# Kernel optimization log

Measured on AMD Instinct MI355X. Metric: run time of the kernel, lower is better.

The kernel has to match this reference:

```python
"""Hybrid decoder layer stack (parallel head groups, Hymba-style integration).

Each layer computes:
  h = RMSNorm(x)
  z = h @ W_in                  single combined projection, columns = [pool | q | k | v]
  A = causal multi-scale pooling mixer on the pool columns (4 channel groups, windows 2/4/8/16)
  B = causal dilated sliding-window attention (8 heads, partial rotary), each head mixing the
      (window, dilation) branches (128,1), (512,4), (2048,16) by their softmax denominators
  x = x + concat(A, B) @ W_out
  x = x + CrossAttn(RMSNorm(x), RMSNorm(mem))            4 heads over 256 memory tokens
  x = x + PEER(RMSNorm(x))                               product-key single-neuron experts
and a final RMSNorm.

Inputs: x (BATCH, SEQ, D_MODEL) f32, mem (BATCH, 256, D_MODEL) f32, positions (BATCH, SEQ) int32,
per-layer parameters stacked on a leading DEPTH axis.
Output: (BATCH, SEQ, D_MODEL).
"""
import jax, jax.numpy as jnp
from jax import lax

D_MODEL = 2048
BATCH = 4
SEQ = 4096
DEPTH = 1

MEM_LEN = 256
POOL_WIDTH = 1024
POOL_WINDOWS = (2, 4, 8, 16)
POOL_GROUPS = len(POOL_WINDOWS)
POOL_GROUP = POOL_WIDTH // POOL_GROUPS
ATTN_HEADS = 8
HEAD_DIM = 128
ATTN_WIDTH = ATTN_HEADS * HEAD_DIM
MIX_WIDTH = POOL_WIDTH + ATTN_WIDTH
IN_COLS = POOL_WIDTH + 3 * ATTN_WIDTH
DILATED_PAIRS = ((128, 1), (512, 4), (2048, 16))
BLOCK = 128
ROPE_THETA = 500000.0
ROPE_DIM = HEAD_DIM // 4
CROSS_HEADS = 4
CROSS_HEAD_DIM = 128
CROSS_WIDTH = CROSS_HEADS * CROSS_HEAD_DIM
PEER_KEYS = 128
PEER_EXPERTS = PEER_KEYS * PEER_KEYS
PEER_HEADS = 8
PEER_QUERY_DIM = 256
PEER_HALF = PEER_QUERY_DIM // 2
PEER_TOPK = 16
PEER_TOKEN_BLOCK = 128
EPS = 1e-6


def rmsnorm(x, g):
    xf = x.astype(jnp.float32)
    y = xf * lax.rsqrt(jnp.mean(xf * xf, axis=-1, keepdims=True) + EPS)
    return (y * g.astype(jnp.float32)).astype(x.dtype)


def rope_partial(t, positions):
    half = ROPE_DIM // 2
    inv = ROPE_THETA ** (-jnp.arange(0, ROPE_DIM, 2, dtype=jnp.float32) / ROPE_DIM)
    ang = positions.astype(jnp.float32)[..., None] * inv
    cos = jnp.cos(ang)[:, :, None, :]
    sin = jnp.sin(ang)[:, :, None, :]
    tr = t[..., :ROPE_DIM].astype(jnp.float32)
    x1, x2 = tr[..., :half], tr[..., half:]
    rot = jnp.concatenate([x1 * cos - x2 * sin, x2 * cos + x1 * sin], axis=-1)
    return jnp.concatenate([rot.astype(t.dtype), t[..., ROPE_DIM:]], axis=-1)


def causal_pool_mixer(p, w_pool, pool_scale):
    B, S, _ = p.shape
    pg = p.reshape(B, S, POOL_GROUPS, POOL_GROUP)
    c = jnp.cumsum(pg.astype(jnp.float32), axis=1)
    t = jnp.arange(S)
    pooled = []
    for g, w in enumerate(POOL_WINDOWS):
        cg = c[:, :, g]
        prev = jnp.pad(cg, ((0, 0), (w, 0), (0, 0)))[:, :S]
        cnt = jnp.minimum(t + 1, w).astype(jnp.float32)[None, :, None]
        pooled.append((cg - prev) / cnt)
    mixed = (jnp.stack(pooled, axis=2) - pg.astype(jnp.float32)).astype(p.dtype)
    y = jnp.einsum('bsgc,gce->bsge', mixed, w_pool) * pool_scale
    return y.reshape(B, S, POOL_WIDTH)


def dilated_branch(q, k, v, window, dilation):
    B, S, H, Dh = q.shape
    L = S // dilation
    w_sub = window // dilation
    nb = -(-L // BLOCK)
    Lp = nb * BLOCK

    def to_sub(t):
        t = t.reshape(B, L, dilation, H, Dh).transpose(0, 2, 3, 1, 4).reshape(B * dilation, H, L, Dh)
        t = jnp.pad(t, ((0, 0), (0, 0), (0, Lp - L), (0, 0)))
        return t.reshape(B * dilation, H, nb, BLOCK, Dh)

    def with_prev(t):
        prev = jnp.pad(t, ((0, 0), (0, 0), (1, 0), (0, 0), (0, 0)))[:, :, :nb]
        return jnp.concatenate([prev, t], axis=3)

    qs = to_sub(q)
    kk = with_prev(to_sub(k))
    vv = with_prev(to_sub(v))
    s = jnp.einsum('ghnqd,ghnkd->ghnqk', qs, kk).astype(jnp.float32)
    ql = jnp.arange(BLOCK)[:, None]
    kl = jnp.arange(2 * BLOCK)[None, :]
    dist = ql + BLOCK - kl
    key_idx = jnp.arange(nb)[:, None, None] * BLOCK - BLOCK + kl[None]
    mask = (dist >= 0) & (dist <= w_sub) & (key_idx >= 0)
    s = jnp.where(mask, s, -jnp.inf)
    m = jnp.max(s, axis=-1, keepdims=True)
    pe = jnp.exp(s - m)
    l = jnp.sum(pe, axis=-1, keepdims=True)
    o = jnp.einsum('ghnqk,ghnkd->ghnqd', pe, vv.astype(jnp.float32)) / l
    lse = (m + jnp.log(l))[..., 0]
    o = o.reshape(B, dilation, H, Lp, Dh)[:, :, :, :L].transpose(0, 3, 1, 2, 4).reshape(B, S, H, Dh)
    lse = lse.reshape(B, dilation, H, Lp)[..., :L].transpose(0, 3, 1, 2).reshape(B, S, H)
    return o, lse


def dilated_attention(q, k, v):
    outs, lses = [], []
    for window, dilation in DILATED_PAIRS:
        o, lse = dilated_branch(q, k, v, window, dilation)
        outs.append(o)
        lses.append(lse)
    wts = jax.nn.softmax(jnp.stack(lses, axis=-1), axis=-1)
    o = sum(wts[..., i, None] * outs[i] for i in range(len(outs)))
    return o.astype(q.dtype)


def memory_cross_attention(h, memn, w_cq, w_ck, w_cv, w_co):
    B, S, _ = h.shape
    M = memn.shape[1]
    q = (h @ w_cq).reshape(B, S, CROSS_HEADS, CROSS_HEAD_DIM) * (CROSS_HEAD_DIM ** -0.5)
    k = (memn @ w_ck).reshape(B, M, CROSS_HEADS, CROSS_HEAD_DIM)
    v = (memn @ w_cv).reshape(B, M, CROSS_HEADS, CROSS_HEAD_DIM)
    s = jnp.einsum('bshd,bmhd->bhsm', q, k).astype(jnp.float32)
    p = jax.nn.softmax(s, axis=-1).astype(v.dtype)
    o = jnp.einsum('bhsm,bmhd->bshd', p, v).reshape(B, S, CROSS_WIDTH)
    return o @ w_co


def peer_ffn(h, w_pq, sub_keys_1, sub_keys_2, w_u, w_v):
    B, S, D = h.shape
    T = B * S
    hf = h.reshape(T, D)
    q = (hf @ w_pq).reshape(T, PEER_HEADS, 2, PEER_HALF)
    s1 = jnp.einsum('thd,kd->thk', q[:, :, 0], sub_keys_1).astype(jnp.float32)
    s2 = jnp.einsum('thd,kd->thk', q[:, :, 1], sub_keys_2).astype(jnp.float32)
    v1, i1 = lax.top_k(s1, PEER_TOPK)
    v2, i2 = lax.top_k(s2, PEER_TOPK)
    cand = (v1[..., :, None] + v2[..., None, :]).reshape(T, PEER_HEADS, PEER_TOPK * PEER_TOPK)
    sc, ci = lax.top_k(cand, PEER_TOPK)
    e1 = jnp.take_along_axis(i1, ci // PEER_TOPK, axis=-1)
    e2 = jnp.take_along_axis(i2, ci % PEER_TOPK, axis=-1)
    experts = e1 * PEER_KEYS + e2
    gates = jax.nn.softmax(sc, axis=-1).astype(h.dtype)
    nblk = T // PEER_TOKEN_BLOCK
    idx = experts.reshape(nblk, PEER_TOKEN_BLOCK, PEER_HEADS * PEER_TOPK)
    gts = gates.reshape(nblk, PEER_TOKEN_BLOCK, PEER_HEADS * PEER_TOPK)

    def expert_block(args):
        hb, ib, gb = args
        u = jnp.take(w_u, ib, axis=0)
        a = jnp.einsum('td,tkd->tk', hb, u)
        c = gb * jax.nn.gelu(a)
        vv = jnp.take(w_v, ib, axis=0)
        return jnp.einsum('tk,tkd->td', c, vv)

    y = lax.map(expert_block, (hf.reshape(nblk, PEER_TOKEN_BLOCK, D), idx, gts))
    return y.reshape(B, S, D)


def setup_inputs(seed: int = 0) -> dict:
    key = jax.random.key(seed)
    ks = jax.random.split(key, 24)
    f32 = jnp.float32

    def nrm(k, shape, scale):
        return jax.random.normal(k, shape, f32) * scale

    def gain(k, shape):
        return 1.0 + 0.02 * jax.random.normal(k, shape, f32)

    offset = jax.random.randint(ks[2], (BATCH, 1), 0, 1024, dtype=jnp.int32)
    positions = offset + jnp.arange(SEQ, dtype=jnp.int32)[None, :]
    return {
        "x": nrm(ks[0], (BATCH, SEQ, D_MODEL), 1.0),
        "mem": nrm(ks[1], (BATCH, MEM_LEN, D_MODEL), 1.0),
        "positions": positions,
        "g_mix": gain(ks[3], (DEPTH, D_MODEL)),
        "w_in": nrm(ks[4], (DEPTH, D_MODEL, IN_COLS), D_MODEL ** -0.5),
        "w_pool": nrm(ks[5], (DEPTH, POOL_GROUPS, POOL_GROUP, POOL_GROUP), POOL_GROUP ** -0.5),
        "pool_scale": 1.0 + 0.1 * jax.random.normal(ks[6], (DEPTH, POOL_GROUPS, POOL_GROUP), f32),
        "w_out": nrm(ks[7], (DEPTH, MIX_WIDTH, D_MODEL), MIX_WIDTH ** -0.5),
        "g_cross": gain(ks[8], (DEPTH, D_MODEL)),
        "g_mem": gain(ks[9], (DEPTH, D_MODEL)),
        "w_cq": nrm(ks[10], (DEPTH, D_MODEL, CROSS_WIDTH), D_MODEL ** -0.5),
        "w_ck": nrm(ks[11], (DEPTH, D_MODEL, CROSS_WIDTH), D_MODEL ** -0.5),
        "w_cv": nrm(ks[12], (DEPTH, D_MODEL, CROSS_WIDTH), D_MODEL ** -0.5),
        "w_co": nrm(ks[13], (DEPTH, CROSS_WIDTH, D_MODEL), CROSS_WIDTH ** -0.5),
        "g_ffn": gain(ks[14], (DEPTH, D_MODEL)),
        "w_pq": nrm(ks[15], (DEPTH, D_MODEL, PEER_HEADS * PEER_QUERY_DIM), D_MODEL ** -0.5),
        "sub_keys_1": nrm(ks[16], (DEPTH, PEER_KEYS, PEER_HALF), PEER_HALF ** -0.5),
        "sub_keys_2": nrm(ks[17], (DEPTH, PEER_KEYS, PEER_HALF), PEER_HALF ** -0.5),
        "w_u": nrm(ks[18], (DEPTH, PEER_EXPERTS, D_MODEL), D_MODEL ** -0.5),
        "w_v": nrm(ks[19], (DEPTH, PEER_EXPERTS, D_MODEL), (PEER_HEADS * PEER_TOPK) ** -0.5),
        "g_final": gain(ks[20], (D_MODEL,)),
    }


def reference(x, mem, positions, g_mix, w_in, w_pool, pool_scale, w_out, g_cross, g_mem,
              w_cq, w_ck, w_cv, w_co, g_ffn, w_pq, sub_keys_1, sub_keys_2, w_u, w_v, g_final):
    B, S, _ = x.shape
    for i in range(DEPTH):
        h = rmsnorm(x, g_mix[i])
        z = h @ w_in[i]
        p = z[..., :POOL_WIDTH]
        q = z[..., POOL_WIDTH:POOL_WIDTH + ATTN_WIDTH].reshape(B, S, ATTN_HEADS, HEAD_DIM)
        k = z[..., POOL_WIDTH + ATTN_WIDTH:POOL_WIDTH + 2 * ATTN_WIDTH].reshape(B, S, ATTN_HEADS, HEAD_DIM)
        v = z[..., POOL_WIDTH + 2 * ATTN_WIDTH:].reshape(B, S, ATTN_HEADS, HEAD_DIM)
        pool_out = causal_pool_mixer(p, w_pool[i], pool_scale[i])
        q = rope_partial(q, positions) * (HEAD_DIM ** -0.5)
        k = rope_partial(k, positions)
        attn_out = dilated_attention(q, k, v).reshape(B, S, ATTN_WIDTH)
        x = x + jnp.concatenate([pool_out, attn_out], axis=-1) @ w_out[i]
        memn = rmsnorm(mem, g_mem[i])
        x = x + memory_cross_attention(rmsnorm(x, g_cross[i]), memn, w_cq[i], w_ck[i], w_cv[i], w_co[i])
        x = x + peer_ffn(rmsnorm(x, g_ffn[i]), w_pq[i], sub_keys_1[i], sub_keys_2[i], w_u[i], w_v[i])
    return rmsnorm(x, g_final)
```

## Files before the change

### kernel.hip

```cpp
#include <hip/hip_runtime.h>
#include <hip/hip_cooperative_groups.h>
#include <stdint.h>
#include <stdio.h>
namespace cg = cooperative_groups;

#ifndef ABL
#define ABL 0
#endif
#ifndef DUP_MASK
#define DUP_MASK 0
#endif
#ifndef MULTI_LAUNCH
#define MULTI_LAUNCH 0
#endif

#define DI __device__ __forceinline__
typedef unsigned short bfr;
using bf16x8 = __attribute__((ext_vector_type(8))) short;
using s16x4  = __attribute__((ext_vector_type(4))) short;
using f32x4  = __attribute__((ext_vector_type(4))) float;
using u32x4  = __attribute__((ext_vector_type(4))) unsigned;
using u32x2  = __attribute__((ext_vector_type(2))) unsigned;
using bf2    = __attribute__((ext_vector_type(2))) __bf16;
using f32x2  = __attribute__((ext_vector_type(2))) float;
using v6u    = __attribute__((ext_vector_type(6))) unsigned;
using v16f   = __attribute__((ext_vector_type(16))) float;
using v32f   = __attribute__((ext_vector_type(32))) float;

constexpr int T_TOK = 16384;
constexpr int NTHREADS = 512;
constexpr int SMEM_BYTES = 151552;
constexpr int NPHASE = 13;

struct Params {
  const float *x, *mem; const int* pos;
  const float *g_mix, *w_in, *w_pool, *pool_scale, *w_out, *g_cross, *g_mem, *w_cq, *w_ck, *w_cv, *w_co, *g_ffn, *w_pq,
              *sk1f, *sk2f, *w_u, *w_v, *g_final;
  float* out;
  bfr *wInT, *wPoolT, *wOutT, *wCqT, *wCkT, *wCvT, *wCoT, *wPqT, *sk1, *sk2;
  unsigned char *wU8, *wV8; float *su, *sv;
  bfr *hbuf, *memn, *kc, *vc;
  bfr *pbuf, *qbuf, *kbuf, *vbuf, *mixed, *ob; float* lse;
  float* xres; bfr *pq, *qc, *oc; int* idx; float* gates;
  unsigned* bar;
  float *rowss1, *rowss2; bfr* x2b;
};

DI unsigned pack2(float a, float b) { bf2 p; p[0] = (__bf16)a; p[1] = (__bf16)b; return __builtin_bit_cast(unsigned, p); }
DI float bflo(unsigned u) { return __uint_as_float(u << 16); }
DI float bfhi(unsigned u) { return __uint_as_float(u & 0xffff0000u); }
DI float wave_sum(float v) {
#pragma unroll
  for (int o = 32; o >= 1; o >>= 1) v += __shfl_xor(v, o);
  return v;
}
DI f32x4 mfma16(bf16x8 a, bf16x8 b, f32x4 c) { return __builtin_amdgcn_mfma_f32_16x16x32_bf16(a, b, c, 0, 0, 0); }
DI s16x4 tr_read(const char* p) {
  return __builtin_amdgcn_ds_read_tr16_b64_v4i16((s16x4 __attribute__((address_space(3)))*)(p));
}

DI void gemm_main(const bfr* __restrict__ A, int lda, const bfr* __restrict__ Bt, int ldb, int K, char* smem,
                  f32x4 (&acc)[4][4]) {
  const int tid = threadIdx.x, lane = tid & 63, wid = tid >> 6, wm = wid >> 1, wn = wid & 1, fr = lane & 15, fq = lane >> 4;
  const int lrow = tid >> 3, lc = tid & 7;
  const int sw = ((lc ^ (lrow & 7)) << 4);
  u32x4 ra[4], rb[2];
  const bfr* ga = A + (size_t)lrow * lda + lc * 8;
  const bfr* gb = Bt + (size_t)lrow * ldb + lc * 8;
#pragma unroll
  for (int m = 0; m < 4; ++m)
#pragma unroll
    for (int n = 0; n < 4; ++n) acc[m][n] = f32x4{0.f, 0.f, 0.f, 0.f};
  const int nk = K >> 6;
#pragma unroll
  for (int i = 0; i < 4; ++i) ra[i] = *(const u32x4*)(ga + (size_t)(64 * i) * lda);
#pragma unroll
  for (int i = 0; i < 2; ++i) rb[i] = *(const u32x4*)(gb + (size_t)(64 * i) * ldb);
  __syncthreads();
#pragma unroll
  for (int i = 0; i < 4; ++i) *(u32x4*)(smem + (lrow + 64 * i) * 128 + sw) = ra[i];
#pragma unroll
  for (int i = 0; i < 2; ++i) *(u32x4*)(smem + 32768 + (lrow + 64 * i) * 128 + sw) = rb[i];
  __syncthreads();
  for (int kt = 0; kt < nk; ++kt) {
    const char* cur = smem + (kt & 1) * 49152;
    char* nxt = smem + ((kt + 1) & 1) * 49152;
    const bool more = (kt + 1 < nk);
    if (more) {
#pragma unroll
      for (int i = 0; i < 4; ++i) ra[i] = *(const u32x4*)(ga + (size_t)(64 * i) * lda + (kt + 1) * 64);
#pragma unroll
      for (int i = 0; i < 2; ++i) rb[i] = *(const u32x4*)(gb + (size_t)(64 * i) * ldb + (kt + 1) * 64);
    }
#pragma unroll
    for (int kk = 0; kk < 2; ++kk) {
      bf16x8 af[4], bf[4];
      const int co = (((kk * 4 + fq) ^ (fr & 7)) << 4);
#pragma unroll
      for (int m = 0; m < 4; ++m) af[m] = *(const bf16x8*)(cur + (wm * 64 + m * 16 + fr) * 128 + co);
#pragma unroll
      for (int n = 0; n < 4; ++n) bf[n] = *(const bf16x8*)(cur + 32768 + (wn * 64 + n * 16 + fr) * 128 + co);
#pragma unroll
      for (int m = 0; m < 4; ++m)
#pragma unroll
        for (int n = 0; n < 4; ++n) acc[m][n] = mfma16(bf[n], af[m], acc[m][n]);
    }
    if (more) {
#pragma unroll
      for (int i = 0; i < 4; ++i) *(u32x4*)(nxt + (lrow + 64 * i) * 128 + sw) = ra[i];
#pragma unroll
      for (int i = 0; i < 2; ++i) *(u32x4*)(nxt + 32768 + (lrow + 64 * i) * 128 + sw) = rb[i];
    }
    __syncthreads();
  }
}

DI void tile_map(int id, int MT, int NT, int& mt, int& nt) {
  if ((NT & 7) == 0 && (MT & 31) == 0) {
    const int round = id >> 8, local = id & 255, xcd = local & 7, j = local >> 3, mtl = j & 3, ntl = j >> 2;
    const int MR = MT >> 5;
    const int mr = round % MR, nr = round / MR;
    mt = mr * 32 + xcd * 4 + mtl;
    nt = nr * 8 + ntl;
  } else {
    mt = id % MT;
    nt = id / MT;
  }
}


#define LAS __attribute__((address_space(3)))
namespace g8 {
constexpr int BM = 256, BK = 64, HALF = 128, HTB = HALF * BK * 2, NXCD = 8, WGM = 8;
DI int lds_byte(int r, int c) { const int st = (r >> 4) * 2 + (c >> 5), rr = r & 15, cc = c & 31, ob = rr * 64 + cc * 2; return st * 1024 + (ob ^ (((ob >> 9) & 1) << 5)); }
DI int perm32(int rho) { const int n = rho >> 4, i = rho & 15; return 8 * (i >> 2) + 4 * n + (i & 3); }
DI void stage_rc(int b, int& R, int& C) { const int st = b / 1024, sb = b % 1024, swz = sb ^ (((sb >> 9) & 1) << 5); R = (st >> 1) * 16 + swz / 64; C = (st & 1) * 32 + (swz % 64) / 2; }
struct Order {
  int nM, nN, nwg, G, c;
  DI void init(int M, int N, int G_, int c_) { nM = M / BM; nN = N / BM; nwg = nM * nN; G = G_; c = c_; }
  DI bool next(int i, int& pm, int& pn) const {
    const long L = (long)i * G + c; if (L >= nwg) return false;
    int wgid = (int)L; { const int q = nwg / NXCD, r = nwg % NXCD, xcd = wgid % NXCD, off = wgid / NXCD; wgid = (xcd < r ? xcd * (q + 1) : r * (q + 1) + (xcd - r) * q) + off; }
    const int nig = WGM * nN, gid = wgid / nig, fm = gid * WGM, gsz = (nM - fm) < WGM ? (nM - fm) : WGM;
    pm = fm + ((wgid % nig) % gsz); pn = (wgid % nig) / gsz; return true;
  }
};
}

template <class Epi>
DI void gemm8(LAS unsigned char* lds, const bfr* A, int lda, const bfr* Bt, int M, int N, int K, int G, int c, const Epi& E, int a_pn_bytes = 0) {
// ... 235 lines not shown
  for (int j = 0; j < 16; ++j) {
    const int hi = max(lst[j], key);
    key = min(lst[j], key);
    lst[j] = hi;
  }
}

template <int O, int N>
DI void bfly(float (&p)[64], int lane) {
  const bool up = (lane & O) != 0;
#pragma unroll
  for (int i = 0; i < N / 2; ++i) {
    const float keep = up ? p[i + N / 2] : p[i];
    const float send = up ? p[i] : p[i + N / 2];
    p[i] = keep + __shfl_xor(send, O);
  }
  if constexpr (O > 1) bfly<O / 2, N / 2>(p, lane);
}

DI void rms_rows2_to_bf16(const float* __restrict__ x0, const float* __restrict__ x1, const float* __restrict__ g,
                          bfr* __restrict__ o0, bfr* __restrict__ o1, int lane) {
  float4 v0[8], v1[8];
#pragma unroll
  for (int j = 0; j < 8; ++j) v0[j] = *(const float4*)(x0 + j * 256 + lane * 4);
#pragma unroll
  for (int j = 0; j < 8; ++j) v1[j] = *(const float4*)(x1 + j * 256 + lane * 4);
  float s0 = 0.f, s1 = 0.f;
#pragma unroll
  for (int j = 0; j < 8; ++j) {
    s0 += v0[j].x * v0[j].x + v0[j].y * v0[j].y + v0[j].z * v0[j].z + v0[j].w * v0[j].w;
    s1 += v1[j].x * v1[j].x + v1[j].y * v1[j].y + v1[j].z * v1[j].z + v1[j].w * v1[j].w;
  }
  s0 = wave_sum(s0);
  s1 = wave_sum(s1);
  const float r0 = rsqrtf(s0 * (1.f / 2048.f) + 1e-6f), r1 = rsqrtf(s1 * (1.f / 2048.f) + 1e-6f);
#pragma unroll
  for (int j = 0; j < 8; ++j) {
    const float4 gg = *(const float4*)(g + j * 256 + lane * 4);
    u32x2 a, c;
    a[0] = pack2(v0[j].x * r0 * gg.x, v0[j].y * r0 * gg.y); a[1] = pack2(v0[j].z * r0 * gg.z, v0[j].w * r0 * gg.w);
    c[0] = pack2(v1[j].x * r1 * gg.x, v1[j].y * r1 * gg.y); c[1] = pack2(v1[j].z * r1 * gg.z, v1[j].w * r1 * gg.w);
    *(u32x2*)(o0 + j * 256 + lane * 4) = a;
    *(u32x2*)(o1 + j * 256 + lane * 4) = c;
  }
}

DI void transpose_tile(const float* __restrict__ W, int K, int N, int k0, int n0, bfr* __restrict__ Wt, float* tile, const float* colscale, const float* rowscale) {
  __syncthreads();
  {
    const int r = threadIdx.x >> 4, c4 = threadIdx.x & 15;
#pragma unroll
    for (int i = 0; i < 2; ++i) {
      const int k = r + 32 * i;
      const float4 v = *(const float4*)(W + (size_t)(k0 + k) * N + n0 + c4 * 4);
      tile[k * 65 + c4 * 4 + 0] = v.x;
      tile[k * 65 + c4 * 4 + 1] = v.y;
      tile[k * 65 + c4 * 4 + 2] = v.z;
      tile[k * 65 + c4 * 4 + 3] = v.w;
    }
  }
  __syncthreads();
  {
    const int n = threadIdx.x >> 3, kc = threadIdx.x & 7;
    u32x4 o;
    const float csv = colscale ? colscale[n0 + n] : 1.0f;
#pragma unroll
    for (int j = 0; j < 4; ++j) {
      const float r0 = rowscale ? rowscale[k0 + kc * 8 + 2 * j] : 1.0f, r1 = rowscale ? rowscale[k0 + kc * 8 + 2 * j + 1] : 1.0f;
      o[j] = pack2(tile[(kc * 8 + 2 * j) * 65 + n] * csv * r0, tile[(kc * 8 + 2 * j + 1) * 65 + n] * csv * r1);
    }
    *(u32x4*)(Wt + (size_t)(n0 + n) * K + k0 + kc * 8) = o;
  }
}

DI void convert_f32_bf16(const float* __restrict__ src, bfr* __restrict__ dst, long n8) {
  for (long i = (long)blockIdx.x * NTHREADS + threadIdx.x; i < n8; i += (long)gridDim.x * NTHREADS) {
    const float4 a = *(const float4*)(src + i * 8);
    const float4 b = *(const float4*)(src + i * 8 + 4);
    u32x4 o;
    o[0] = pack2(a.x, a.y); o[1] = pack2(a.z, a.w); o[2] = pack2(b.x, b.y); o[3] = pack2(b.z, b.w);
    *(u32x4*)(dst + i * 8) = o;
  }
}

DI void transpose_strip(const float* __restrict__ W, int K, int N, int k0, int n0, bfr* __restrict__ Wt, float* tile,
                        const float* colscale, const float* rowscale) {
  const int tid = threadIdx.x;
  __syncthreads();
  {
    const int c4 = tid & 63, r = tid >> 6;
    float4 v[8];
#pragma unroll
    for (int i = 0; i < 8; ++i) v[i] = *(const float4*)(W + (size_t)(k0 + r + 8 * i) * N + n0 + c4 * 4);
#pragma unroll
    for (int i = 0; i < 8; ++i) {
      float* t = tile + (r + 8 * i) * 257 + c4 * 4;
      t[0] = v[i].x; t[1] = v[i].y; t[2] = v[i].z; t[3] = v[i].w;
    }
  }
  __syncthreads();
#pragma unroll
  for (int j = 0; j < 4; ++j) {
    const int task = tid + 512 * j, n = task >> 3, kc = task & 7;
    const float csv = colscale ? colscale[n0 + n] : 1.0f;
    u32x4 o;
#pragma unroll
    for (int e = 0; e < 4; ++e) {
      const int k = kc * 8 + 2 * e;
      const float r0 = rowscale ? rowscale[k0 + k] : 1.0f, r1 = rowscale ? rowscale[k0 + k + 1] : 1.0f;
      o[e] = pack2(tile[k * 257 + n] * csv * r0, tile[(k + 1) * 257 + n] * csv * r1);
    }
    *(u32x4*)(Wt + (size_t)(n0 + n) * K + k0 + kc * 8) = o;
  }
}

template <bool isv>
// ... 21 lines not shown
    if (lane == 0) scl[rr] = amax * (1.f / 6.0f);
    u32x4 o4;
#pragma unroll
    for (int c = 0; c < 4; ++c) {
      const float4 t0 = v[2 * c], t1 = v[2 * c + 1];
      unsigned w = 0;
      w = __builtin_amdgcn_cvt_scalef32_pk_fp4_f32(w, t0.x * inv, t0.y * inv, 1.0f, 0);
      w = __builtin_amdgcn_cvt_scalef32_pk_fp4_f32(w, t0.z * inv, t0.w * inv, 1.0f, 1);
      w = __builtin_amdgcn_cvt_scalef32_pk_fp4_f32(w, t1.x * inv, t1.y * inv, 1.0f, 2);
      w = __builtin_amdgcn_cvt_scalef32_pk_fp4_f32(w, t1.z * inv, t1.w * inv, 1.0f, 3);
      o4[c] = w;
    }
    *(u32x4*)(out8 + (size_t)rr * 1024 + lane * 16) = o4;
  };
  for (int rr = worker; rr < 16384; rr += 2 * nworkers) {
    const int rb = rr + nworkers;
    const bool hasb = rb < 16384;
    const float* s0 = tbl + (size_t)rr * 2048;
    const float* s1 = tbl + (size_t)(hasb ? rb : rr) * 2048;
    float4 va[8], vb[8];
#pragma unroll
    for (int j = 0; j < 2; ++j)
#pragma unroll
      for (int q = 0; q < 4; ++q) va[j * 4 + q] = *(const float4*)(s0 + j * 1024 + lane * 16 + q * 4);
#pragma unroll
    for (int j = 0; j < 2; ++j)
#pragma unroll
      for (int q = 0; q < 4; ++q) vb[j * 4 + q] = *(const float4*)(s1 + j * 1024 + lane * 16 + q * 4);
    finish(va, rr);
    if (hasb) finish(vb, rb);
  }
}

DI void phase_prep(const Params& p, char* smem) {
  const int lane = threadIdx.x & 63, wid = threadIdx.x >> 6;
  for (int r2 = blockIdx.x * 8 + wid; r2 < (T_TOK + 1024) / 2; r2 += gridDim.x * 8) {
    const int r = 2 * r2;
    if (r < T_TOK) rms_rows2_to_bf16(p.x + (size_t)r * 2048, p.x + (size_t)(r + 1) * 2048, p.g_mix, p.hbuf + (size_t)r * 2048, p.hbuf + (size_t)(r + 1) * 2048, lane);
    else rms_rows2_to_bf16(p.mem + (size_t)(r - T_TOK) * 2048, p.mem + (size_t)(r + 1 - T_TOK) * 2048, p.g_mem, p.memn + (size_t)(r - T_TOK) * 2048, p.memn + (size_t)(r + 1 - T_TOK) * 2048, lane);
  }
  float* tile = (float*)smem;
  for (int id0 = blockIdx.x; id0 < 1296; id0 += gridDim.x) {
    int id = id0;
    const float* W; bfr* Wt; int K, N; const float* cs = nullptr; const float* rsc = nullptr;
    if (id < 512) { W = p.w_in; Wt = p.wInT; K = 2048; N = 4096; }
    else if ((id -= 512) < 256) { W = p.w_out; Wt = p.wOutT; K = 2048; N = 2048; }
    else if ((id -= 256) < 256) { W = p.w_pq; Wt = p.wPqT; K = 2048; N = 2048; rsc = p.g_ffn; }
    else if ((id -= 256) < 64) { W = p.w_cq; Wt = p.wCqT; K = 2048; N = 512; rsc = p.g_cross; }
    else if ((id -= 64) < 64) { W = p.w_ck; Wt = p.wCkT; K = 2048; N = 512; }
    else if ((id -= 64) < 64) { W = p.w_cv; Wt = p.wCvT; K = 2048; N = 512; }
    else if ((id -= 64) < 64) { W = p.w_co; Wt = p.wCoT; K = 512; N = 2048; }
    else { id -= 64; const int g = id >> 2; id &= 3; W = p.w_pool + g * 65536; Wt = p.wPoolT + g * 65536; K = 256; N = 256; cs = p.pool_scale + g * 256; }
    const int ntn = N >> 8;
    const int kt = id / ntn, nt = id % ntn;
    transpose_strip(W, K, N, kt * 64, nt * 256, Wt, tile, cs, rsc);
  }
  for (int i = blockIdx.x * NTHREADS + threadIdx.x; i < T_TOK; i += gridDim.x * NTHREADS) { p.rowss1[i] = 0.f; p.rowss2[i] = 0.f; }
  convert_f32_bf16(p.sk1f, p.sk1, 128 * 128 / 8);
  convert_f32_bf16(p.sk2f, p.sk2, 128 * 128 / 8);
  quant_rows_fp4<true>(p, blockIdx.x * 8 + wid, gridDim.x * 8, lane);
}

DI void phase_inproj(const Params& p, char* smem) {
  auto epi = [&](const Acc8& acc0, int pm, int pn, int wr, int wc, int fr, int fq) {
    const int region = pn >> 2;
    if (region == 0) {
      G8_FOREACH8(acc0, pm, pn, wr, wc, fr, fq, ai, bj, m, row, col) {
        *(u32x4*)(p.pbuf + (size_t)row * 1024 + col) = pack8(acc0[ai][bj][m][0], acc0[ai][bj][m][1], 1.0f);
      }
    } else {
      bfr* dst = (region == 1) ? p.qbuf : (region == 2 ? p.kbuf : p.vbuf);
      const float scale = (region == 1) ? 0.08838834764831845f : 1.0f;
      const bool rope = (region != 3) && (wc == 0);
#pragma unroll
      for (int ai = 0; ai < 2; ++ai)
#pragma unroll
        for (int m = 0; m < 4; ++m) {
          const int row = 256 * pm + 128 * ai + 64 * wr + 16 * m + fr;
          const int b = row >> 12, t = row & 4095;
          float sn[8], cs[8];
          if (rope) {
            const float posf = (float)p.pos[row];
#pragma unroll
            for (int e = 0; e < 8; ++e) {
              const int j = (8 * fq + e) & 15;
              const float inv = exp2f(-(float)j * (18.931568569324174f / 16.0f));
              sincosf(posf * inv, &sn[e], &cs[e]);
            }
          }
#pragma unroll
          for (int bj = 0; bj < 2; ++bj) {
            const int h = (pn & 3) * 2 + bj;
            f32x4 v0 = acc0[ai][bj][m][0], v1 = acc0[ai][bj][m][1];
            if (rope) {
#pragma unroll
              for (int i = 0; i < 4; ++i) {
                const float o0 = __shfl_xor(v0[i], 32), o1 = __shfl_xor(v1[i], 32);
                v0[i] = (fq < 2) ? v0[i] * cs[i] - o0 * sn[i] : v0[i] * cs[i] + o0 * sn[i];
                v1[i] = (fq < 2) ? v1[i] * cs[4 + i] - o1 * sn[4 + i] : v1[i] * cs[4 + i] + o1 * sn[4 + i];
              }
            }
            bfr* drow = dst + ((size_t)((b * 8 + h) * 4096 + t)) * 128 + 32 * wc + 8 * fq;
            *(u32x4*)(drow) = pack8(v0, v1, scale);
          }
        }
    }
  };
  gemm8((LAS unsigned char*)smem, p.hbuf, 2048, p.wInT, T_TOK, 4096, 2048, gridDim.x, blockIdx.x, epi);
}

DI void phase_mix_attn(const Params& p, char* smem) {
  const int tid = threadIdx.x, lane = tid & 63, w = tid >> 6, fr = lane & 15, fq = lane >> 4;
  {
    char* sK = smem;
    char* sV = smem + 65536;
    u32x4 kr[8], vr[8];
    bf16x8 qn[4];
    auto decode = [&](int id, int& br, int& dl, int& bh, int& r, int& l0) {
      br = id >> 10;
      const int rem = id & 1023;
      dl = (br == 0) ? 1 : (br == 1 ? 4 : 16);
      const int nblk = 32 / dl;
      bh = rem >> 5;
      const int rn = rem & 31;
      r = rn / nblk;
      l0 = (rn % nblk) * 128;
    };
    auto issue = [&](int id) {
      int br, dl, bh, r, l0;
      decode(id, br, dl, bh, r, l0);
      const size_t base = (size_t)bh * 4096 * 128 + (size_t)r * 128;
      const bfr* Kb = p.kbuf + base;
      const bfr* Vb = p.vbuf + base;
      const int kvstride = dl * 128, key0 = l0 - 128;
#pragma unroll
      for (int i = 0; i < 8; ++i) {
        const int e = tid + i * 512, key = e >> 4, c = e & 15, lk = key0 + key;
        const int lkc = lk < 0 ? 0 : lk;
        const unsigned msk = lk < 0 ? 0u : 0xffffffffu;
        kr[i] = *(const u32x4*)(Kb + (long)lkc * kvstride + c * 8);
        vr[i] = *(const u32x4*)(Vb + (long)lkc * kvstride + c * 8);
        kr[i] &= u32x4{msk, msk, msk, msk};
        vr[i] &= u32x4{msk, msk, msk, msk};
      }
      const bfr* qrow = p.qbuf + base + (long)(l0 + w * 16 + fr) * kvstride;
#pragma unroll
      for (int kk = 0; kk < 4; ++kk) qn[kk] = *(const bf16x8*)(qrow + kk * 32 + fq * 8);
    };
    const bool remap = (gridDim.x == 256);
    const int nround = remap ? 12 : (3072 + (int)gridDim.x - 1) / (int)gridDim.x;
    auto item_of = [&](int k) -> int {
      if (!remap) return k * (int)gridDim.x + (int)blockIdx.x;
      const int xcd = blockIdx.x & 7, slot = blockIdx.x >> 3;
      const int bh = (k / 3) * 8 + xcd, br = k % 3;
      return (br * 32 + bh) * 32 + slot;
    };
    if (item_of(0) < 3072) issue(item_of(0));
    for (int k = 0; k < nround; ++k) {
      const int id = item_of(k);
      if (id >= 3072) break;
      __syncthreads();
#pragma unroll
      for (int i = 0; i < 8; ++i) {
        const int e = tid + i * 512, key = e >> 4, c = e & 15;
        *(u32x4*)(sK + key * 256 + ((c ^ (key & 15)) << 4)) = kr[i];
        *(u32x4*)(sV + key * 288 + c * 16) = vr[i];
      }
      bf16x8 qf[4];
#pragma unroll
      for (int kk = 0; kk < 4; ++kk) qf[kk] = qn[kk];
      __syncthreads();
      const int nid = (k + 1 < nround) ? item_of(k + 1) : 3072;
      if (nid < 3072) issue(nid);
      int br, dl, bh, r, l0;
      decode(id, br, dl, bh, r, l0);
      float mx, l;
      const int b = bh >> 3, h = bh & 7;
      const int tt = b * 4096 + (l0 + w * 16 + fr) * dl + r;
      bfr* obase = p.ob + (size_t)br * T_TOK * 1024 + h * 128;
      const int tq0 = b * 4096 + r, lw = l0 + w * 16;
      attn_compute<true>(qf, l0, l0 - 128, smem,
                         [&](int q) { return obase + (size_t)(tq0 + (lw + q) * dl) * 1024; }, mx, l);
      if (fq == 0) p.lse[(size_t)br * T_TOK * 8 + (size_t)tt * 8 + h] = mx + __builtin_amdgcn_logf(l);
    }
  }
  for (int id = 3072 + blockIdx.x; id < 3072 + 256; id += gridDim.x) {
    {
      const int ci = id - 3072;
      const int sub = tid >> 7, cgp = tid & 127;
// ... 31 lines not shown
      }
    }
  }
}

DI void phase_pool_combine(const Params& p, char* smem) {
  const int tid = threadIdx.x;
  {
    auto epi = [&](const Acc8& acc0, int pm, int pn, int wr, int wc, int fr, int fq) {
      G8_FOREACH8(acc0, pm, pn, wr, wc, fr, fq, ai, bj, m, row, col) {
        *(u32x4*)(p.hbuf + (size_t)row * 2048 + col) = pack8(acc0[ai][bj][m][0], acc0[ai][bj][m][1], 1.0f);
      }
    };
    gemm8((LAS unsigned char*)smem, p.mixed, 1024, p.wPoolT, T_TOK, 1024, 256, gridDim.x, blockIdx.x, epi, 512);
  }
  for (long i = (long)blockIdx.x * NTHREADS + tid; i < (long)T_TOK * 8 * 16; i += (long)gridDim.x * NTHREADS) {
    const int dc = (int)(i & 15), h = (int)((i >> 4) & 7);
    const long tt = i >> 7;
    const float l0 = p.lse[tt * 8 + h], l1 = p.lse[(size_t)T_TOK * 8 + tt * 8 + h], l2 = p.lse[(size_t)2 * T_TOK * 8 + tt * 8 + h];
    const float mx = fmaxf(l0, fmaxf(l1, l2));
    float w0 = __builtin_amdgcn_exp2f(l0 - mx), w1 = __builtin_amdgcn_exp2f(l1 - mx), w2 = __builtin_amdgcn_exp2f(l2 - mx);
    const float inv = 1.f / (w0 + w1 + w2);
    w0 *= inv; w1 *= inv; w2 *= inv;
    if (ABL == 3) { w0 = 0.f; w1 = 0.f; w2 = 0.f; }
    const size_t off = (size_t)tt * 1024 + h * 128 + dc * 8;
    const u32x4 a = *(const u32x4*)(p.ob + off);
    const u32x4 b = *(const u32x4*)(p.ob + (size_t)T_TOK * 1024 + off);
    const u32x4 c = *(const u32x4*)(p.ob + (size_t)2 * T_TOK * 1024 + off);
    u32x4 o;
#pragma unroll
    for (int e = 0; e < 4; ++e)
      o[e] = pack2(w0 * bflo(a[e]) + w1 * bflo(b[e]) + w2 * bflo(c[e]), w0 * bfhi(a[e]) + w1 * bfhi(b[e]) + w2 * bfhi(c[e]));
    *(u32x4*)(p.hbuf + (size_t)tt * 2048 + 1024 + h * 128 + dc * 8) = o;
  }
}

template <bool RESID_BF16>
DI void phase_gemm_resid(const bfr* A, int lda, const bfr* Bt, int K, const void* resid, bfr* xb, float* rowss, char* smem) {
  auto epi = [&](const Acc8& acc0, int pm, int pn, int wr, int wc, int fr, int fq) {
#pragma unroll
    for (int ai = 0; ai < 2; ++ai)
#pragma unroll
      for (int m = 0; m < 4; ++m) {
        const int row = 256 * pm + 128 * ai + 64 * wr + 16 * m + fr;
        float ss = 0.f;
#pragma unroll
        for (int bj = 0; bj < 2; ++bj) {
// ... 376 lines not shown
    }
    float ss = 0.f;
#pragma unroll
    for (int i = 0; i < 16; ++i) { ys[i] += hs[i]; ss += ys[i][0] * ys[i][0] + ys[i][1] * ys[i][1]; }
    float ye[32];
#pragma unroll
    for (int i = 0; i < 16; ++i) {
      ye[2 * i] = flag4 ? ys[i][1] : ys[i][0];
      ye[2 * i + 1] = flag4 ? ys[i][0] : ys[i][1];
    }
    ss = wave_sum(ss);
    const float rs = rsqrtf(ss * (1.f / 2048.f) + 1e-6f);
#pragma unroll
    for (int j = 0; j < 2; ++j)
#pragma unroll
      for (int q = 0; q < 4; ++q) {
        const float4 gq = *(const float4*)(p.g_final + j * 1024 + lane * 16 + q * 4);
        const int b0 = j * 16 + q * 4;
        float4 o;
        o.x = ye[b0] * rs * gq.x; o.y = ye[b0 + 1] * rs * gq.y; o.z = ye[b0 + 2] * rs * gq.z; o.w = ye[b0 + 3] * rs * gq.w;
        *(float4*)(p.out + (size_t)tok * 2048 + j * 1024 + lane * 16 + q * 4) = o;
      }
  }
}

DI void grid_barrier(unsigned* ctr, unsigned& epoch) {
  asm volatile("s_waitcnt vmcnt(0)" ::: "memory");
  __syncthreads();
  if (threadIdx.x == 0) {
    __builtin_amdgcn_fence(__ATOMIC_RELEASE, "agent");
    asm volatile("s_waitcnt vmcnt(0)" ::: "memory");
    __hip_atomic_fetch_add(ctr, 1u, __ATOMIC_RELAXED, __HIP_MEMORY_SCOPE_AGENT);
    const unsigned target = (epoch + 1u) * gridDim.x;
    unsigned spins = 0;
    while (__hip_atomic_load(ctr, __ATOMIC_RELAXED, __HIP_MEMORY_SCOPE_AGENT) < target) {
      __builtin_amdgcn_s_sleep(1);
      if (++spins > (1u << 24)) break;
    }
    __builtin_amdgcn_fence(__ATOMIC_ACQUIRE, "agent");
    asm volatile("s_waitcnt vmcnt(0)" ::: "memory");
  }
  __syncthreads();
  epoch += 1u;
}

#define XB_TMO      128
#define XB_XCNT(j)  (256  + 64 * (j))
#define XB_XSUB(j)  (1280 + 64 * (j))
#define XB_XGEN(j)  (2304 + 64 * (j))
#define XB_TOP      3328
#define XB_TOPGEN   3392
#define XCD_BAR_WORDS 3456
#define XB_SPIN_CAP (1u << 20)
DI unsigned xb_ld(unsigned* p)              { return __hip_atomic_load(p, __ATOMIC_RELAXED, __HIP_MEMORY_SCOPE_AGENT); }
DI unsigned xb_add(unsigned* p, unsigned v) { return __hip_atomic_fetch_add(p, v, __ATOMIC_RELAXED, __HIP_MEMORY_SCOPE_AGENT); }
DI unsigned xb_xcc_id() { return (unsigned)__builtin_amdgcn_s_getreg((3 << 11) | 20) & 0xFu; }
#define XB_SPIN(cond, bar) do { unsigned _sp = 0; while (cond) { __builtin_amdgcn_s_sleep(1); \
    if ((++_sp & 255u) == 0u) { if (xb_ld(&(bar)[XB_TMO])) break; if (_sp > XB_SPIN_CAP) { atomicAdd(&(bar)[XB_TMO], 1u); break; } } } } while (0)
struct XcdBarrier { unsigned* bar; unsigned x; volatile LAS unsigned* st; };
DI XcdBarrier xcd_barrier_post(unsigned* bar, volatile LAS unsigned* st) {
  XcdBarrier b; b.bar = bar; b.x = xb_xcc_id(); b.st = st;
  if (threadIdx.x == 0) (void)xb_add(&bar[XB_XCNT(b.x)], 1u);
  return b;
}
DI void xcd_barrier_complete(unsigned* bar, unsigned x, unsigned& nloc, unsigned& nx) {
  const unsigned G = gridDim.x * gridDim.y * gridDim.z;
// ... 20 lines not shown
    const unsigned gen = old / nloc;
    if (old + 1u == (gen + 1u) * nloc) {
      __builtin_amdgcn_fence(__ATOMIC_RELEASE, "agent");
      asm volatile("s_waitcnt vmcnt(0)" ::: "memory");
      const unsigned og = xb_add(&bar[XB_TOP], 1u);
      const unsigned tg = og / nx;
      if (og + 1u == (tg + 1u) * nx) xb_add(&bar[XB_TOPGEN], 1u);
      else XB_SPIN(xb_ld(&bar[XB_TOPGEN]) == tg, bar);
      __builtin_amdgcn_fence(__ATOMIC_ACQUIRE, "agent");
      xb_add(&bar[XB_XGEN(b.x)], 1u);
      asm volatile("s_waitcnt vmcnt(0)" ::: "memory");
    } else {
      XB_SPIN(xb_ld(&bar[XB_XGEN(b.x)]) == gen, bar);
      __builtin_amdgcn_fence(__ATOMIC_ACQUIRE, "agent");
      asm volatile("s_waitcnt vmcnt(0)" ::: "memory");
    }
  }
  __syncthreads();
}

__global__ void __launch_bounds__(NTHREADS) mega(Params p, int phase_lo, int phase_hi) {
  __shared__ __attribute__((aligned(16))) char smem[SMEM_BYTES];
  cg::grid_group grid = cg::this_grid();
  unsigned epoch = 0;
  volatile LAS unsigned* xst = (volatile LAS unsigned*)(smem + SMEM_BYTES - 16);
  if (threadIdx.x == 0) { xst[0] = 0u; xst[1] = 0u; }
  __syncthreads();
  const XcdBarrier xbar = xcd_barrier_post(p.bar + 64, xst);
  if (phase_hi > 1000) grid.sync();
#define PHASE(k, call) if (phase_lo <= (k) && (k) < phase_hi) { if ((k) > phase_lo) { xcd_barrier(xbar); } call; if ((DUP_MASK >> (k)) & 1) { xcd_barrier(xbar); call; } }
  PHASE(0, phase_prep(p, smem))
  PHASE(1, phase_inproj(p, smem))
  PHASE(2, phase_mix_attn(p, smem))
  PHASE(3, phase_pool_combine(p, smem))
  PHASE(4, phase_gemm_resid<false>(p.hbuf, 2048, p.wOutT, 2048, p.x, p.x2b, p.rowss1, smem))
  PHASE(6, phase_cross_proj(p, smem))
  PHASE(7, phase_cross_attn(p, smem))
  if (ABL != 2) PHASE(8, phase_gemm_resid<true>(p.oc, 512, p.wCoT, 512, p.x2b, p.hbuf, p.rowss2, smem))
  PHASE(10, phase_gemm_pq(p, smem))
  PHASE(11, phase_peer_route(p, smem))
  PHASE(12, phase_peer_expert(p))
}

extern "C" void kernel_launch(void* const* d_in, const int* in_sizes, int n_in, void* d_out, int out_size, void* d_ws,
                              size_t ws_size, hipStream_t stream) {
  Params p{};
  p.x = (const float*)d_in[0]; p.mem = (const float*)d_in[1]; p.pos = (const int*)d_in[2];
  p.g_mix = (const float*)d_in[3]; p.w_in = (const float*)d_in[4]; p.w_pool = (const float*)d_in[5];
  p.pool_scale = (const float*)d_in[6]; p.w_out = (const float*)d_in[7]; p.g_cross = (const float*)d_in[8];
  p.g_mem = (const float*)d_in[9]; p.w_cq = (const float*)d_in[10]; p.w_ck = (const float*)d_in[11];
  p.w_cv = (const float*)d_in[12]; p.w_co = (const float*)d_in[13]; p.g_ffn = (const float*)d_in[14];
  p.w_pq = (const float*)d_in[15]; p.sk1f = (const float*)d_in[16]; p.sk2f = (const float*)d_in[17];
  p.w_u = (const float*)d_in[18]; p.w_v = (const float*)d_in[19]; p.g_final = (const float*)d_in[20];
  p.out = (float*)d_out;
  char* ws = (char*)d_ws;
  size_t off = 0;
  auto take = [&](size_t bytes) { char* r = ws + off; off += (bytes + 255) & ~(size_t)255; return r; };
  const size_t MB = 1024 * 1024;
  p.wInT = (bfr*)take(16 * MB); p.wPoolT = (bfr*)take(512 * 1024); p.wOutT = (bfr*)take(8 * MB);
  p.wCqT = (bfr*)take(2 * MB); p.wCkT = (bfr*)take(2 * MB); p.wCvT = (bfr*)take(2 * MB); p.wCoT = (bfr*)take(2 * MB);
  p.wPqT = (bfr*)take(8 * MB); p.sk1 = (bfr*)take(32768); p.sk2 = (bfr*)take(32768);
  p.wU8 = (unsigned char*)take(32 * MB); p.wV8 = (unsigned char*)take(32 * MB);
  p.su = (float*)take(65536); p.sv = (float*)take(65536);
  p.memn = (bfr*)take(4 * MB); p.kc = (bfr*)take(1 * MB); p.vc = (bfr*)take(1 * MB);
  p.hbuf = (bfr*)take(64 * MB);
  p.bar = (unsigned*)take(256 + XCD_BAR_WORDS * 4);
  p.rowss1 = (float*)take(65536); p.rowss2 = (float*)take(65536);
  const size_t r2 = off;
  p.qbuf = (bfr*)take(32 * MB); p.kbuf = (bfr*)take(32 * MB); p.vbuf = (bfr*)take(32 * MB);
  p.pbuf = (bfr*)take(32 * MB); p.mixed = (bfr*)take(32 * MB); p.ob = (bfr*)take(96 * MB);
  p.lse = (float*)take((size_t)3 * T_TOK * 8 * 4);
  const size_t end1 = off;
  off = r2;
  p.xres = (float*)take(128 * MB); p.pq = (bfr*)take(64 * MB); p.x2b = p.pq; p.qc = (bfr*)take(16 * MB); p.oc = (bfr*)take(16 * MB);
  p.idx = (int*)take(8 * MB); p.gates = (float*)take(8 * MB);
  const size_t end2 = off;
  const size_t need = end1 > end2 ? end1 : end2;
  if (need > ws_size) { fprintf(stderr, "workspace too small: need %zu have %zu\n", need, ws_size); return; }

  static int grid_blocks = 0;
  if (!grid_blocks) {
    int dev = 0, cus = 0, per_cu = 0;
    hipGetDevice(&dev);
    hipDeviceGetAttribute(&cus, hipDeviceAttributeMultiprocessorCount, dev);
    hipOccupancyMaxActiveBlocksPerMultiprocessor(&per_cu, mega, NTHREADS, 0);
    if (per_cu < 1) per_cu = 1;
    if (per_cu > 1) per_cu = 1;
    grid_blocks = cus * per_cu;
  }
  hipMemsetAsync(p.bar, 0, 256 + XCD_BAR_WORDS * 4, stream);
// ... 10 lines not shown
```

Measured before the change: 1.671 ms.

## Precompute RoPE sin/cos table, use nontemporal loads, defer K/V masking, drop dead code

Builds a per-token cos/sin table for the rotary dimensions during the prep phase, so the in-projection epilogue loads it instead of calling sincosf for every element. Uses nontemporal loads for streaming reads in the RMSNorm, weight-transpose and quantization paths to reduce cache pollution. Moves the causal masking of K/V from load time to the shared-memory store, shortening the live range of the loaded registers. Also removes unused GEMM, transpose and barrier helpers and the ablation macros. The table adds about 2 MB of workspace plus a small extra write pass in prep.

After: 1.658 ms. Within noise of the previous version (-0.8%).

```diff
diff --git a/kernel.hip b/kernel.hip
--- a/kernel.hip
+++ b/kernel.hip
@@ -4,9 +4,6 @@
 #include <stdio.h>
 namespace cg = cooperative_groups;
 
-#ifndef ABL
-#define ABL 0
-#endif
 #ifndef DUP_MASK
 #define DUP_MASK 0
 #endif
@@ -44,11 +41,13 @@
   float* xres; bfr *pq, *qc, *oc; int* idx; float* gates;
   unsigned* bar;
   float *rowss1, *rowss2; bfr* x2b;
+  float* ropetab;
 };
 
 DI unsigned pack2(float a, float b) { bf2 p; p[0] = (__bf16)a; p[1] = (__bf16)b; return __builtin_bit_cast(unsigned, p); }
 DI float bflo(unsigned u) { return __uint_as_float(u << 16); }
 DI float bfhi(unsigned u) { return __uint_as_float(u & 0xffff0000u); }
+DI float4 ldnt4(const float* p) { const f32x4 v = __builtin_nontemporal_load((const f32x4*)p); return make_float4(v[0], v[1], v[2], v[3]); }
 DI float wave_sum(float v) {
 #pragma unroll
   for (int o = 32; o >= 1; o >>= 1) v += __shfl_xor(v, o);
@@ -57,75 +56,6 @@
 DI f32x4 mfma16(bf16x8 a, bf16x8 b, f32x4 c) { return __builtin_amdgcn_mfma_f32_16x16x32_bf16(a, b, c, 0, 0, 0); }
 DI s16x4 tr_read(const char* p) {
   return __builtin_amdgcn_ds_read_tr16_b64_v4i16((s16x4 __attribute__((address_space(3)))*)(p));
-}
-
-DI void gemm_main(const bfr* __restrict__ A, int lda, const bfr* __restrict__ Bt, int ldb, int K, char* smem,
-                  f32x4 (&acc)[4][4]) {
-  const int tid = threadIdx.x, lane = tid & 63, wid = tid >> 6, wm = wid >> 1, wn = wid & 1, fr = lane & 15, fq = lane >> 4;
-  const int lrow = tid >> 3, lc = tid & 7;
-  const int sw = ((lc ^ (lrow & 7)) << 4);
-  u32x4 ra[4], rb[2];
-  const bfr* ga = A + (size_t)lrow * lda + lc * 8;
-  const bfr* gb = Bt + (size_t)lrow * ldb + lc * 8;
-#pragma unroll
-  for (int m = 0; m < 4; ++m)
-#pragma unroll
-    for (int n = 0; n < 4; ++n) acc[m][n] = f32x4{0.f, 0.f, 0.f, 0.f};
-  const int nk = K >> 6;
-#pragma unroll
-  for (int i = 0; i < 4; ++i) ra[i] = *(const u32x4*)(ga + (size_t)(64 * i) * lda);
-#pragma unroll
-  for (int i = 0; i < 2; ++i) rb[i] = *(const u32x4*)(gb + (size_t)(64 * i) * ldb);
-  __syncthreads();
-#pragma unroll
-  for (int i = 0; i < 4; ++i) *(u32x4*)(smem + (lrow + 64 * i) * 128 + sw) = ra[i];
-#pragma unroll
-  for (int i = 0; i < 2; ++i) *(u32x4*)(smem + 32768 + (lrow + 64 * i) * 128 + sw) = rb[i];
-  __syncthreads();
-  for (int kt = 0; kt < nk; ++kt) {
-    const char* cur = smem + (kt & 1) * 49152;
-    char* nxt = smem + ((kt + 1) & 1) * 49152;
-    const bool more = (kt + 1 < nk);
-    if (more) {
-#pragma unroll
-      for (int i = 0; i < 4; ++i) ra[i] = *(const u32x4*)(ga + (size_t)(64 * i) * lda + (kt + 1) * 64);
-#pragma unroll
-      for (int i = 0; i < 2; ++i) rb[i] = *(const u32x4*)(gb + (size_t)(64 * i) * ldb + (kt + 1) * 64);
-    }
-#pragma unroll
-    for (int kk = 0; kk < 2; ++kk) {
-      bf16x8 af[4], bf[4];
-      const int co = (((kk * 4 + fq) ^ (fr & 7)) << 4);
-#pragma unroll
-      for (int m = 0; m < 4; ++m) af[m] = *(const bf16x8*)(cur + (wm * 64 + m * 16 + fr) * 128 + co);
-#pragma unroll
-      for (int n = 0; n < 4; ++n) bf[n] = *(const bf16x8*)(cur + 32768 + (wn * 64 + n * 16 + fr) * 128 + co);
-#pragma unroll
-      for (int m = 0; m < 4; ++m)
-#pragma unroll
-        for (int n = 0; n < 4; ++n) acc[m][n] = mfma16(bf[n], af[m], acc[m][n]);
-    }
-    if (more) {
-#pragma unroll
-      for (int i = 0; i < 4; ++i) *(u32x4*)(nxt + (lrow + 64 * i) * 128 + sw) = ra[i];
-#pragma unroll
-      for (int i = 0; i < 2; ++i) *(u32x4*)(nxt + 32768 + (lrow + 64 * i) * 128 + sw) = rb[i];
-    }
-    __syncthreads();
-  }
-}
-
-DI void tile_map(int id, int MT, int NT, int& mt, int& nt) {
-  if ((NT & 7) == 0 && (MT & 31) == 0) {
-    const int round = id >> 8, local = id & 255, xcd = local & 7, j = local >> 3, mtl = j & 3, ntl = j >> 2;
-    const int MR = MT >> 5;
-    const int mr = round % MR, nr = round / MR;
-    mt = mr * 32 + xcd * 4 + mtl;
-    nt = nr * 8 + ntl;
-  } else {
-    mt = id % MT;
-    nt = id / MT;
-  }
 }
 
 
@@ -407,9 +337,9 @@
                           bfr* __restrict__ o0, bfr* __restrict__ o1, int lane) {
   float4 v0[8], v1[8];
 #pragma unroll
-  for (int j = 0; j < 8; ++j) v0[j] = *(const float4*)(x0 + j * 256 + lane * 4);
-#pragma unroll
-  for (int j = 0; j < 8; ++j) v1[j] = *(const float4*)(x1 + j * 256 + lane * 4);
+  for (int j = 0; j < 8; ++j) v0[j] = ldnt4(x0 + j * 256 + lane * 4);
+#pragma unroll
+  for (int j = 0; j < 8; ++j) v1[j] = ldnt4(x1 + j * 256 + lane * 4);
   float s0 = 0.f, s1 = 0.f;
 #pragma unroll
   for (int j = 0; j < 8; ++j) {
@@ -430,34 +360,6 @@
   }
 }
 
-DI void transpose_tile(const float* __restrict__ W, int K, int N, int k0, int n0, bfr* __restrict__ Wt, float* tile, const float* colscale, const float* rowscale) {
-  __syncthreads();
-  {
-    const int r = threadIdx.x >> 4, c4 = threadIdx.x & 15;
-#pragma unroll
-    for (int i = 0; i < 2; ++i) {
-      const int k = r + 32 * i;
-      const float4 v = *(const float4*)(W + (size_t)(k0 + k) * N + n0 + c4 * 4);
-      tile[k * 65 + c4 * 4 + 0] = v.x;
-      tile[k * 65 + c4 * 4 + 1] = v.y;
-      tile[k * 65 + c4 * 4 + 2] = v.z;
-      tile[k * 65 + c4 * 4 + 3] = v.w;
-    }
-  }
-  __syncthreads();
-  {
-    const int n = threadIdx.x >> 3, kc = threadIdx.x & 7;
-    u32x4 o;
-    const float csv = colscale ? colscale[n0 + n] : 1.0f;
-#pragma unroll
-    for (int j = 0; j < 4; ++j) {
-      const float r0 = rowscale ? rowscale[k0 + kc * 8 + 2 * j] : 1.0f, r1 = rowscale ? rowscale[k0 + kc * 8 + 2 * j + 1] : 1.0f;
-      o[j] = pack2(tile[(kc * 8 + 2 * j) * 65 + n] * csv * r0, tile[(kc * 8 + 2 * j + 1) * 65 + n] * csv * r1);
-    }
-    *(u32x4*)(Wt + (size_t)(n0 + n) * K + k0 + kc * 8) = o;
-  }
-}
-
 DI void convert_f32_bf16(const float* __restrict__ src, bfr* __restrict__ dst, long n8) {
   for (long i = (long)blockIdx.x * NTHREADS + threadIdx.x; i < n8; i += (long)gridDim.x * NTHREADS) {
     const float4 a = *(const float4*)(src + i * 8);
@@ -476,7 +378,7 @@
     const int c4 = tid & 63, r = tid >> 6;
     float4 v[8];
 #pragma unroll
-    for (int i = 0; i < 8; ++i) v[i] = *(const float4*)(W + (size_t)(k0 + r + 8 * i) * N + n0 + c4 * 4);
+    for (int i = 0; i < 8; ++i) v[i] = ldnt4(W + (size_t)(k0 + r + 8 * i) * N + n0 + c4 * 4);
 #pragma unroll
     for (int i = 0; i < 8; ++i) {
       float* t = tile + (r + 8 * i) * 257 + c4 * 4;
@@ -544,11 +446,11 @@
 #pragma unroll
     for (int j = 0; j < 2; ++j)
 #pragma unroll
-      for (int q = 0; q < 4; ++q) va[j * 4 + q] = *(const float4*)(s0 + j * 1024 + lane * 16 + q * 4);
+      for (int q = 0; q < 4; ++q) va[j * 4 + q] = ldnt4(s0 + j * 1024 + lane * 16 + q * 4);
 #pragma unroll
     for (int j = 0; j < 2; ++j)
 #pragma unroll
-      for (int q = 0; q < 4; ++q) vb[j * 4 + q] = *(const float4*)(s1 + j * 1024 + lane * 16 + q * 4);
+      for (int q = 0; q < 4; ++q) vb[j * 4 + q] = ldnt4(s1 + j * 1024 + lane * 16 + q * 4);
     finish(va, rr);
     if (hasb) finish(vb, rb);
   }
@@ -578,6 +480,13 @@
     transpose_strip(W, K, N, kt * 64, nt * 256, Wt, tile, cs, rsc);
   }
   for (int i = blockIdx.x * NTHREADS + threadIdx.x; i < T_TOK; i += gridDim.x * NTHREADS) { p.rowss1[i] = 0.f; p.rowss2[i] = 0.f; }
+  for (int i = blockIdx.x * NTHREADS + threadIdx.x; i < T_TOK * 16; i += gridDim.x * NTHREADS) {
+    const int j = i & 15;
+    const float inv = exp2f(-(float)j * (18.931568569324174f / 16.0f));
+    float sn, cs;
+    sincosf((float)p.pos[i >> 4] * inv, &sn, &cs);
+    *(float2*)(p.ropetab + (size_t)i * 2) = make_float2(cs, sn);
+  }
   convert_f32_bf16(p.sk1f, p.sk1, 128 * 128 / 8);
   convert_f32_bf16(p.sk2f, p.sk2, 128 * 128 / 8);
   quant_rows_fp4<true>(p, blockIdx.x * 8 + wid, gridDim.x * 8, lane);
@@ -602,12 +511,11 @@
           const int b = row >> 12, t = row & 4095;
           float sn[8], cs[8];
           if (rope) {
-            const float posf = (float)p.pos[row];
-#pragma unroll
-            for (int e = 0; e < 8; ++e) {
-              const int j = (8 * fq + e) & 15;
-              const float inv = exp2f(-(float)j * (18.931568569324174f / 16.0f));
-              sincosf(posf * inv, &sn[e], &cs[e]);
+            const float4* tp = (const float4*)(p.ropetab + ((size_t)row * 16 + 8 * (fq & 1)) * 2);
+#pragma unroll
+            for (int e2 = 0; e2 < 4; ++e2) {
+              const float4 t = tp[e2];
+              cs[2 * e2] = t.x; sn[2 * e2] = t.y; cs[2 * e2 + 1] = t.z; sn[2 * e2 + 1] = t.w;
             }
           }
 #pragma unroll
@@ -638,6 +546,7 @@
     char* sV = smem + 65536;
     u32x4 kr[8], vr[8];
     bf16x8 qn[4];
+    int pend_key0 = 0;
     auto decode = [&](int id, int& br, int& dl, int& bh, int& r, int& l0) {
       br = id >> 10;
       const int rem = id & 1023;
@@ -662,9 +571,9 @@
         const unsigned msk = lk < 0 ? 0u : 0xffffffffu;
         kr[i] = *(const u32x4*)(Kb + (long)lkc * kvstride + c * 8);
         vr[i] = *(const u32x4*)(Vb + (long)lkc * kvstride + c * 8);
-        kr[i] &= u32x4{msk, msk, msk, msk};
-        vr[i] &= u32x4{msk, msk, msk, msk};
-      }
+        (void)msk;
+      }
+      pend_key0 = key0;
       const bfr* qrow = p.qbuf + base + (long)(l0 + w * 16 + fr) * kvstride;
 #pragma unroll
       for (int kk = 0; kk < 4; ++kk) qn[kk] = *(const bf16x8*)(qrow + kk * 32 + fq * 8);
@@ -685,8 +594,10 @@
 #pragma unroll
       for (int i = 0; i < 8; ++i) {
         const int e = tid + i * 512, key = e >> 4, c = e & 15;
-        *(u32x4*)(sK + key * 256 + ((c ^ (key & 15)) << 4)) = kr[i];
-        *(u32x4*)(sV + key * 288 + c * 16) = vr[i];
+        const unsigned msk = (pend_key0 + key) < 0 ? 0u : 0xffffffffu;
+        const u32x4 m4 = u32x4{msk, msk, msk, msk};
+        *(u32x4*)(sK + key * 256 + ((c ^ (key & 15)) << 4)) = kr[i] & m4;
+        *(u32x4*)(sV + key * 288 + c * 16) = vr[i] & m4;
       }
       bf16x8 qf[4];
 #pragma unroll
@@ -764,7 +675,6 @@
     float w0 = __builtin_amdgcn_exp2f(l0 - mx), w1 = __builtin_amdgcn_exp2f(l1 - mx), w2 = __builtin_amdgcn_exp2f(l2 - mx);
     const float inv = 1.f / (w0 + w1 + w2);
     w0 *= inv; w1 *= inv; w2 *= inv;
-    if (ABL == 3) { w0 = 0.f; w1 = 0.f; w2 = 0.f; }
     const size_t off = (size_t)tt * 1024 + h * 128 + dc * 8;
     const u32x4 a = *(const u32x4*)(p.ob + off);
     const u32x4 b = *(const u32x4*)(p.ob + (size_t)T_TOK * 1024 + off);
@@ -1187,26 +1097,6 @@
         *(float4*)(p.out + (size_t)tok * 2048 + j * 1024 + lane * 16 + q * 4) = o;
       }
   }
-}
-
-DI void grid_barrier(unsigned* ctr, unsigned& epoch) {
-  asm volatile("s_waitcnt vmcnt(0)" ::: "memory");
-  __syncthreads();
-  if (threadIdx.x == 0) {
-    __builtin_amdgcn_fence(__ATOMIC_RELEASE, "agent");
-    asm volatile("s_waitcnt vmcnt(0)" ::: "memory");
-    __hip_atomic_fetch_add(ctr, 1u, __ATOMIC_RELAXED, __HIP_MEMORY_SCOPE_AGENT);
-    const unsigned target = (epoch + 1u) * gridDim.x;
-    unsigned spins = 0;
-    while (__hip_atomic_load(ctr, __ATOMIC_RELAXED, __HIP_MEMORY_SCOPE_AGENT) < target) {
-      __builtin_amdgcn_s_sleep(1);
-      if (++spins > (1u << 24)) break;
-    }
-    __builtin_amdgcn_fence(__ATOMIC_ACQUIRE, "agent");
-    asm volatile("s_waitcnt vmcnt(0)" ::: "memory");
-  }
-  __syncthreads();
-  epoch += 1u;
 }
 
 #define XB_TMO      128
@@ -1273,7 +1163,6 @@
 __global__ void __launch_bounds__(NTHREADS) mega(Params p, int phase_lo, int phase_hi) {
   __shared__ __attribute__((aligned(16))) char smem[SMEM_BYTES];
   cg::grid_group grid = cg::this_grid();
-  unsigned epoch = 0;
   volatile LAS unsigned* xst = (volatile LAS unsigned*)(smem + SMEM_BYTES - 16);
   if (threadIdx.x == 0) { xst[0] = 0u; xst[1] = 0u; }
   __syncthreads();
@@ -1287,7 +1176,7 @@
   PHASE(4, phase_gemm_resid<false>(p.hbuf, 2048, p.wOutT, 2048, p.x, p.x2b, p.rowss1, smem))
   PHASE(6, phase_cross_proj(p, smem))
   PHASE(7, phase_cross_attn(p, smem))
-  if (ABL != 2) PHASE(8, phase_gemm_resid<true>(p.oc, 512, p.wCoT, 512, p.x2b, p.hbuf, p.rowss2, smem))
+  PHASE(8, phase_gemm_resid<true>(p.oc, 512, p.wCoT, 512, p.x2b, p.hbuf, p.rowss2, smem))
   PHASE(10, phase_gemm_pq(p, smem))
   PHASE(11, phase_peer_route(p, smem))
   PHASE(12, phase_peer_expert(p))
@@ -1317,6 +1206,7 @@
   p.hbuf = (bfr*)take(64 * MB);
   p.bar = (unsigned*)take(256 + XCD_BAR_WORDS * 4);
   p.rowss1 = (float*)take(65536); p.rowss2 = (float*)take(65536);
+  p.ropetab = (float*)take((size_t)T_TOK * 16 * 2 * 4);
   const size_t r2 = off;
   p.qbuf = (bfr*)take(32 * MB); p.kbuf = (bfr*)take(32 * MB); p.vbuf = (bfr*)take(32 * MB);
   p.pbuf = (bfr*)take(32 * MB); p.mixed = (bfr*)take(32 * MB); p.ob = (bfr*)take(96 * MB);
```
